# Kernel optimization log

Hardware: AMD Instinct MI355X
Metric: run time of the kernel (lower is better)

## Reference

```python
"""Hybrid bidirectional encoder layer (Hymba-style parallel head groups) applied to two request batches with shared weights.

Inputs:  x_prompt (BATCH, SEQ, D_MODEL), x_sample (DEC_BATCH, DEC_SEQ, D_MODEL), per-layer weights stacked on a leading DEPTH axis.
Outputs: (y_prompt (BATCH, SEQ, D_MODEL), y_sample (DEC_BATCH, DEC_SEQ, D_MODEL)).

Per layer:
  h = RMSNorm(x); one combined input projection -> [q_A | k_A | v_A | q_B | k_B | v_B]
  mixer A: LongNet mixture of dilated sliding-window attentions, (window, dilation) in (128,1),(512,4),(2048,16),
           keys at offsets +-d, +-2d, ... up to window/2 on each side plus self, taken by stride; the three results are
           merged with weights proportional to their softmax denominators. QK-norm, ALiBi on true distance.
  mixer B: banded grouped-query attention, |t-s| <= 128, learned per-head sink logit, QK-norm, ALiBi.
  each mixer output is RMS-normalised, concatenated and passed through one output projection; residual add.
  channel mixer: RMSNorm -> up-projection (gate|value) -> centred depthwise conv (width 3) -> SiLU(gate)*value -> down; residual add.
"""
import jax, jax.numpy as jnp
from jax import lax
import numpy as np

D_MODEL = 1024
BATCH = 1
SEQ = 16384
DEPTH = 1
DEC_BATCH = 16
DEC_SEQ = 2048

HEAD_DIM = 64
N_HEADS_A = 8
N_HEADS_B = 8
N_KV_B = 2
WIDTH_A = N_HEADS_A * HEAD_DIM
WIDTH_B = N_HEADS_B * HEAD_DIM
KV_WIDTH_B = N_KV_B * HEAD_DIM
MIX_WIDTH = WIDTH_A + WIDTH_B
IN_WIDTH = 3 * WIDTH_A + WIDTH_B + 2 * KV_WIDTH_B
DILATED_CONFIGS = ((128, 1), (512, 4), (2048, 16))
WINDOW_B = 128
D_FF = 2816
CONV_WIDTH = 3
EPS = 1e-6
NEG_INF = -1e30


def alibi_slopes():
    n = N_HEADS_A + N_HEADS_B
    h = np.arange(1, n + 1, dtype=np.float32)
    s = np.exp2(-8.0 * h / n).astype(np.float32)
    return jnp.asarray(s[N_HEADS_B:]), jnp.asarray(s[:N_HEADS_B])


def rms_norm(x, g):
    xf = x.astype(jnp.float32)
    y = xf * lax.rsqrt(jnp.mean(xf * xf, axis=-1, keepdims=True) + EPS)
    return (y * g.astype(jnp.float32)).astype(x.dtype)


def banded_attention(q, k, v, key_valid, radius, dist_scale, slopes, sink=None):
    """Bidirectional banded attention with |offset| <= radius, computed in blocks of size radius.
    q: (N, L, G, R, dh); k, v: (N, L, G, dh); key_valid: (N, L) bool; slopes: (G, R);
    dist_scale converts offsets to true token distance for ALiBi; sink: (G, R) or None.
    Returns out (N, L, G, R, dh) float32 and log-denominator lse (N, L, G, R) float32."""
    n, L, G, R, dh = q.shape
    blk = radius
    nb = -(-L // blk)
    pad = nb * blk - L
    q = jnp.pad(q, ((0, 0), (0, pad), (0, 0), (0, 0), (0, 0)))
    kv_pad = ((0, 0), (blk, pad + blk), (0, 0), (0, 0))
    k = jnp.pad(k, kv_pad)
    v = jnp.pad(v, kv_pad)
    valid = jnp.pad(key_valid, ((0, 0), (blk, pad + blk)))

    def windows(a):
        a = a.reshape((n, nb + 2, blk) + a.shape[2:])
        return jnp.concatenate([a[:, :-2], a[:, 1:-1], a[:, 2:]], axis=2)

    kw, vw, mw = windows(k), windows(v), windows(valid)
    qb = q.reshape(n, nb, blk, G, R, dh)
    s = jnp.einsum('nbqgrd,nbkgd->nbgrqk', qb, kw).astype(jnp.float32) * (dh ** -0.5)
    rel = jnp.arange(3 * blk)[None, :] - blk - jnp.arange(blk)[:, None]
    dist = jnp.abs(rel).astype(jnp.float32) * dist_scale
    s = s - slopes.astype(jnp.float32)[:, :, None, None] * dist
    allowed = (jnp.abs(rel) <= radius)[None, None, None, None] & mw[:, :, None, None, None, :]
    s = jnp.where(allowed, s, NEG_INF)
    m = jnp.max(s, axis=-1)
    if sink is not None:
        sk = sink.astype(jnp.float32)[None, None, :, :, None]
        m = jnp.maximum(m, sk)
    p = jnp.exp(s - m[..., None])
    denom = jnp.sum(p, axis=-1)
    if sink is not None:
        denom = denom + jnp.exp(sk - m)
    o = jnp.einsum('nbgrqk,nbkgd->nbqgrd', p.astype(v.dtype), vw).astype(jnp.float32)
    denom_t = jnp.transpose(denom, (0, 1, 4, 2, 3))
    m_t = jnp.transpose(m, (0, 1, 4, 2, 3))
    o = o / denom_t[..., None]
    lse = m_t + jnp.log(denom_t)
    o = o.reshape(n, nb * blk, G, R, dh)[:, :L]
    lse = lse.reshape(n, nb * blk, G, R)[:, :L]
    return o, lse


def dilated_attention(q, k, v, slopes):
    """Mixture of dilated sliding windows. q, k, v: (B, S, H, dh); slopes: (H,). Returns (B, S, H, dh) float32."""
    b, S, H, dh = q.shape
    outs, lses = [], []
    for window, d in DILATED_CONFIGS:
        radius = window // (2 * d)
        Sd = -(-S // d) * d
        pad = ((0, 0), (0, Sd - S), (0, 0), (0, 0))

        def split(a):
            a = a.reshape((b, Sd // d, d) + a.shape[2:])
            a = jnp.swapaxes(a, 1, 2)
            return a.reshape((b * d, Sd // d) + a.shape[3:])

        def merge(a):
            a = a.reshape((b, d, Sd // d) + a.shape[2:])
            a = jnp.swapaxes(a, 1, 2)
            return a.reshape((b, Sd) + a.shape[3:])[:, :S]

        valid = jnp.broadcast_to(jnp.arange(Sd) < S, (b, Sd))
        qs = split(jnp.pad(q, pad))[:, :, :, None]
        ks = split(jnp.pad(k, pad))
        vs = split(jnp.pad(v, pad))
        o, lse = banded_attention(qs, ks, vs, split(valid), radius, float(d), slopes[:, None])
        outs.append(merge(o[:, :, :, 0]))
        lses.append(merge(lse[:, :, :, 0]))
    w = jax.nn.softmax(jnp.stack(lses, axis=0), axis=0)
    return jnp.sum(w[..., None] * jnp.stack(outs, axis=0), axis=0)


def encoder_layer(x, norm1, w_in, q_norm_a, k_norm_a, q_norm_b, k_norm_b, sink_b,
                  out_norm_a, out_norm_b, w_out, norm2, w_up, conv_w, conv_b, w_down):
    b, S, _ = x.shape
    slopes_a, slopes_b = alibi_slopes()
    h = rms_norm(x, norm1)
    proj = h @ w_in
    cuts = [WIDTH_A, 2 * WIDTH_A, 3 * WIDTH_A, 3 * WIDTH_A + WIDTH_B, 3 * WIDTH_A + WIDTH_B + KV_WIDTH_B]
    qa, ka, va, qb, kb, vb = jnp.split(proj, cuts, axis=-1)

    qa = rms_norm(qa.reshape(b, S, N_HEADS_A, HEAD_DIM), q_norm_a)
    ka = rms_norm(ka.reshape(b, S, N_HEADS_A, HEAD_DIM), k_norm_a)
    va = va.reshape(b, S, N_HEADS_A, HEAD_DIM)
    ya = dilated_attention(qa, ka, va, slopes_a).astype(x.dtype).reshape(b, S, WIDTH_A)

    rep = N_HEADS_B // N_KV_B
    qb = rms_norm(qb.reshape(b, S, N_KV_B, rep, HEAD_DIM), q_norm_b)
    kb = rms_norm(kb.reshape(b, S, N_KV_B, HEAD_DIM), k_norm_b)
    vb = vb.reshape(b, S, N_KV_B, HEAD_DIM)
    valid = jnp.ones((b, S), dtype=bool)
    yb, _ = banded_attention(qb, kb, vb, valid, WINDOW_B, 1.0,
                             slopes_b.reshape(N_KV_B, rep), sink_b.reshape(N_KV_B, rep))
    yb = yb.astype(x.dtype).reshape(b, S, WIDTH_B)

    y = jnp.concatenate([rms_norm(ya, out_norm_a), rms_norm(yb, out_norm_b)], axis=-1)
    x = x + y @ w_out

    u = rms_norm(x, norm2) @ w_up
    half = CONV_WIDTH // 2
    up = jnp.pad(u, ((0, 0), (half, half), (0, 0)))
    c = conv_b
    for j in range(CONV_WIDTH):
        c = c + up[:, j:j + S] * conv_w[j]
    gate, val = jnp.split(c, 2, axis=-1)
    return x + (jax.nn.silu(gate) * val) @ w_down


def setup_inputs(seed: int = 0) -> dict:
    key = jax.random.key(seed)
    ks = jax.random.split(key, 20)
    f32 = jnp.float32

    def nrm(k, shape, scale):
        return jax.random.normal(k, shape, f32) * scale

    def gain(k, shape):
        return 1.0 + 0.02 * jax.random.normal(k, shape, f32)

    return {
        'x_prompt': nrm(ks[0], (BATCH, SEQ, D_MODEL), 1.0),
        'x_sample': nrm(ks[1], (DEC_BATCH, DEC_SEQ, D_MODEL), 1.0),
        'norm1': gain(ks[2], (DEPTH, D_MODEL)),
        'w_in': nrm(ks[3], (DEPTH, D_MODEL, IN_WIDTH), D_MODEL ** -0.5),
        'q_norm_a': gain(ks[4], (DEPTH, HEAD_DIM)),
        'k_norm_a': gain(ks[5], (DEPTH, HEAD_DIM)),
        'q_norm_b': gain(ks[6], (DEPTH, HEAD_DIM)),
        'k_norm_b': gain(ks[7], (DEPTH, HEAD_DIM)),
        'sink_b': nrm(ks[8], (DEPTH, N_HEADS_B), 0.1),
        'out_norm_a': gain(ks[9], (DEPTH, WIDTH_A)),
        'out_norm_b': gain(ks[10], (DEPTH, WIDTH_B)),
        'w_out': nrm(ks[11], (DEPTH, MIX_WIDTH, D_MODEL), MIX_WIDTH ** -0.5),
        'norm2': gain(ks[12], (DEPTH, D_MODEL)),
        'w_up': nrm(ks[13], (DEPTH, D_MODEL, 2 * D_FF), D_MODEL ** -0.5),
        'conv_w': nrm(ks[14], (DEPTH, CONV_WIDTH, 2 * D_FF), CONV_WIDTH ** -0.5),
        'conv_b': nrm(ks[15], (DEPTH, 2 * D_FF), 0.02),
        'w_down': nrm(ks[16], (DEPTH, D_FF, D_MODEL), D_FF ** -0.5),
    }


def reference(x_prompt, x_sample, norm1, w_in, q_norm_a, k_norm_a, q_norm_b, k_norm_b, sink_b,
              out_norm_a, out_norm_b, w_out, norm2, w_up, conv_w, conv_b, w_down):
    y_prompt = x_prompt
    y_sample = x_sample
    for l in range(DEPTH):
        layer_args = (norm1[l], w_in[l], q_norm_a[l], k_norm_a[l], q_norm_b[l], k_norm_b[l], sink_b[l],
                      out_norm_a[l], out_norm_b[l], w_out[l], norm2[l], w_up[l], conv_w[l], conv_b[l], w_down[l])
        y_prompt = encoder_layer(y_prompt, *layer_args)
        y_sample = encoder_layer(y_sample, *layer_args)
    return (y_prompt, y_sample)
```

## Files before the change

kernel.hip:

```cpp
#include <hip/hip_runtime.h>
#include <hip/hip_cooperative_groups.h>
#include <cstdio>
#include <cstdint>
namespace cg = cooperative_groups;
namespace pg8 {
#define PG8_LAS __attribute__((address_space(3)))
typedef unsigned short bf16_t;
typedef short bf16x8 __attribute__((ext_vector_type(8)));
typedef float f32x4 __attribute__((ext_vector_type(4)));
typedef unsigned u32x4 __attribute__((ext_vector_type(4)));
constexpr int BM = 256, BK = 64, HALF = 128, HTB = HALF * BK * 2  , STAGE_BYTES = 8 * HTB, NXCD = 8, WGM = 8;

__host__ __device__ __forceinline__ int lds_byte(int r, int c) { const int st = (r >> 4) * 2 + (c >> 5), rr = r & 15, cc = c & 31, ob = rr * 64 + cc * 2; return st * 1024 + (ob ^ (((ob >> 9) & 1) << 5)); }
__host__ __device__ __forceinline__ void stage_rc(int b, int& R, int& C) { const int st = b / 1024, sb = b % 1024, swz = sb ^ (((sb >> 9) & 1) << 5); R = (st >> 1) * 16 + swz / 64; C = (st & 1) * 32 + (swz % 64) / 2; }
__host__ __device__ __forceinline__ int perm32(int rho) { const int n = rho >> 4, i = rho & 15; return 8 * (i >> 2) + 4 * n + (i & 3); }

struct Unit { int pm, pn; };
struct Gemm { const bf16_t* A; const bf16_t* Bt; int M, N, K; int a_tile_rows; };

struct StaticOrder {
    int nM, nN, nwg, G, c;
    __host__ __device__ void init(int M, int N, int G_, int c_) { nM = M / BM; nN = N / BM; nwg = nM * nN; G = G_; c = c_; }
    __host__ __device__ bool next(int i, Unit& u) const {
        const long L = (long)i * G + c; if (L >= nwg) return false;
// ... 330 lines not shown
constexpr int RING_BYTES = 131072, XCH_OFF = RING_BYTES, MISC_OFF = XCH_OFF + 8192, LDS_BYTES = 147456;

#define LAS __attribute__((address_space(3)))
typedef unsigned short bf16;
typedef unsigned v4u __attribute__((ext_vector_type(4)));
typedef float f32x4 __attribute__((ext_vector_type(4)));
typedef float f32x16 __attribute__((ext_vector_type(16)));
typedef short bf16x8 __attribute__((ext_vector_type(8)));
typedef short s16x4 __attribute__((ext_vector_type(4)));
using pg8::cvtpk;
__device__ __forceinline__ float bf_lo(unsigned w) { return __uint_as_float(w << 16); }
__device__ __forceinline__ float bf_hi(unsigned w) { return __uint_as_float(w & 0xffff0000u); }
__device__ __forceinline__ float wave_sum(float v) {
#pragma unroll
    for (int o = 1; o < 64; o <<= 1) v += __shfl_xor(v, o);
    return v;
}
__device__ __forceinline__ float wave_max(float v) {
#pragma unroll
    for (int o = 1; o < 64; o <<= 1) v = fmaxf(v, __shfl_xor(v, o));
    return v;
}

#define GAS __attribute__((address_space(1)))
#define RLX_AGENT __ATOMIC_RELAXED, __HIP_MEMORY_SCOPE_AGENT
#define XB_TMO      128
#define XB_XCNT(j)  (256  + 64 * (j))
#define XB_XSUB(j)  (1280 + 64 * (j))
#define XB_XGEN(j)  (2304 + 64 * (j))
#define XB_TOP      3328
#define XB_TOPGEN   3392
#define XCD_BAR_WORDS 3456
#define XB_SPIN_CAP (1u << 18)

__device__ __forceinline__ unsigned xb_ld(unsigned* p)              { return __hip_atomic_load(p, __ATOMIC_RELAXED, __HIP_MEMORY_SCOPE_AGENT); }
__device__ __forceinline__ unsigned xb_add(unsigned* p, unsigned v) { return __hip_atomic_fetch_add(p, v, __ATOMIC_RELAXED, __HIP_MEMORY_SCOPE_AGENT); }
__device__ __forceinline__ unsigned xb_xcc_id() { return (unsigned)__builtin_amdgcn_s_getreg((3 << 11) | 20) & 0xFu; }
#define XB_SPIN(cond, bar) do { unsigned _sp = 0; while (cond) { __builtin_amdgcn_s_sleep(1); \
    if ((++_sp & 255u) == 0u) { if (xb_ld(&(bar)[XB_TMO])) break; if (_sp > XB_SPIN_CAP) { atomicAdd(&(bar)[XB_TMO], 1u); break; } } } } while (0)

struct XcdBarrier {
    unsigned* bar; unsigned x;
    volatile LAS unsigned* st;
};

__device__ __forceinline__ XcdBarrier xcd_barrier_post(unsigned* bar, volatile LAS unsigned* st) {
    XcdBarrier b; b.bar = bar; b.x = xb_xcc_id(); b.st = st;
    if (threadIdx.x == 0) (void)xb_add(&bar[XB_XCNT(b.x)], 1u);
    return b;
}
__device__ __forceinline__ void xcd_barrier_complete(unsigned* bar, unsigned x, unsigned& nloc, unsigned& nx) {
    const unsigned G = gridDim.x * gridDim.y * gridDim.z;
    unsigned sum, cnt, mine, sp = 0u;
    for (;;) {
        sum = 0u; cnt = 0u; mine = 0u;
#pragma unroll
        for (unsigned j = 0; j < 16; ++j) { const unsigned c = xb_ld(&bar[XB_XCNT(j)]); sum += c; cnt += (c > 0u) ? 1u : 0u; mine = (j == x) ? c : mine; }
        if (sum == G) break;
        __builtin_amdgcn_s_sleep(1);
        if ((++sp & 255u) == 0u) { if (xb_ld(&bar[XB_TMO])) break; if (sp > XB_SPIN_CAP) { atomicAdd(&bar[XB_TMO], 1u); break; } }
    }
    nloc = mine > 0u ? mine : 1u; nx = cnt > 0u ? cnt : 1u;
}

__device__ __forceinline__ void xcd_barrier(const XcdBarrier& b) {
    asm volatile("s_waitcnt vmcnt(0)" ::: "memory");
    __syncthreads();
    if (threadIdx.x == 0) {
        unsigned* bar = b.bar;
        __builtin_amdgcn_s_waitcnt(0);
        unsigned nloc = b.st[0], nx = b.st[1];
        if (nloc == 0u) { xcd_barrier_complete(bar, b.x, nloc, nx); b.st[0] = nloc; b.st[1] = nx; }
        const unsigned old = xb_add(&bar[XB_XSUB(b.x)], 1u);
        const unsigned gen = old / nloc;
        if (old + 1u == (gen + 1u) * nloc) {
            __builtin_amdgcn_fence(__ATOMIC_RELEASE, "agent");
            asm volatile("s_waitcnt vmcnt(0)" ::: "memory");
            const unsigned og = xb_add(&bar[XB_TOP], 1u);
            const unsigned tg = og / nx;
            if (og + 1u == (tg + 1u) * nx) xb_add(&bar[XB_TOPGEN], 1u);
            else XB_SPIN(xb_ld(&bar[XB_TOPGEN]) == tg, bar);
            __builtin_amdgcn_fence(__ATOMIC_ACQUIRE, "agent");
            xb_add(&bar[XB_XGEN(b.x)], 1u);
            asm volatile("s_waitcnt vmcnt(0)" ::: "memory");
        } else {
            XB_SPIN(xb_ld(&bar[XB_XGEN(b.x)]) == gen, bar);
            __builtin_amdgcn_fence(__ATOMIC_ACQUIRE, "agent");
            asm volatile("s_waitcnt vmcnt(0)" ::: "memory");
        }
    }
    __syncthreads();
}

template <int MAP  >
__device__ __forceinline__ void p0_transpose_item(const float* W, int K, int N, bf16* WT, const float* kgain, LAS float* scr, int item, int lane) {
    const int nblk = N / 32, kb = item / nblk, nb = item % nblk, k0 = 64 * kb, n0 = 32 * nb;
#pragma unroll 8
    for (int i = 0; i < 32; ++i) { const int kk = 2 * i + (lane >> 5); float v = W[(size_t)(k0 + kk) * N + n0 + (lane & 31)]; if (kgain) v *= kgain[k0 + kk]; scr[kk * 33 + (lane & 31)] = v; }
    asm volatile("s_waitcnt lgkmcnt(0)" ::: "memory");
    const int c = lane & 7;
    int r0 = n0;
    if (MAP == 2) { const int hs = n0 >> 6; r0 = 256 * (hs >> 2) + 128 * ((n0 >> 5) & 1) + 32 * (hs & 3); }
    if (MAP == 1) r0 = n0 < DFF ? ((n0 >> 7) * 256 + (n0 & 127)) : ((((n0 - DFF) >> 7) * 256) + 128 + ((n0 - DFF) & 127));
#pragma unroll
    for (int j = 0; j < 4; ++j) { const int n = (lane >> 3) + 8 * j; const LAS float* s = scr + (8 * c) * 33 + n;
        v4u o; o.x = cvtpk(s[0 * 33], s[1 * 33]); o.y = cvtpk(s[2 * 33], s[3 * 33]); o.z = cvtpk(s[4 * 33], s[5 * 33]); o.w = cvtpk(s[6 * 33], s[7 * 33]);
        *(v4u*)(WT + (size_t)(r0 + n) * K + k0 + 8 * c) = o; }
    asm volatile("s_waitcnt lgkmcnt(0)" ::: "memory");
}
__device__ __forceinline__ void rows4_to_bf16(const float* xrow, bf16* orow, float* ssq, int lane) {
    f32x4 v[4][4]; float s[4];
#pragma unroll
    for (int k = 0; k < 4; ++k)
#pragma unroll
        for (int j = 0; j < 4; ++j) v[k][j] = ((const f32x4*)(xrow + (size_t)k * DM) + lane)[64 * j];
#pragma unroll
    for (int k = 0; k < 4; ++k) { s[k] = 0.f;
#pragma unroll
        for (int j = 0; j < 4; ++j) s[k] += (v[k][j].x * v[k][j].x + v[k][j].y * v[k][j].y) + (v[k][j].z * v[k][j].z + v[k][j].w * v[k][j].w);
        unsigned long long* o8 = (unsigned long long*)(orow + (size_t)k * DM) + lane;
#pragma unroll
        for (int j = 0; j < 4; ++j) o8[64 * j] = (unsigned long long)cvtpk(v[k][j].x, v[k][j].y) | ((unsigned long long)cvtpk(v[k][j].z, v[k][j].w) << 32); }
#pragma unroll
    for (int o = 1; o < 64; o <<= 1) {
#pragma unroll
        for (int k = 0; k < 4; ++k) s[k] += __shfl_xor(s[k], o); }
    if (lane < 4) ssq[lane] = lane == 0 ? s[0] : lane == 1 ? s[1] : lane == 2 ? s[2] : s[3];
}

template <int NKEYS, int NTHR>
__device__ __forceinline__ void stage_load(v4u (&kr)[NKEYS * 8 / NTHR], v4u (&vr)[NKEYS * 8 / NTHR], const bf16* kbase, const bf16* vbase, int tok0, int dshift, int kidx0, int Ls, int t) {
    constexpr int NIT = NKEYS * 8 / NTHR;
    const int c = t & 7;
#pragma unroll
    for (int it = 0; it < NIT; ++it) { const int rho = (it * NTHR + t) >> 3, kidx = kidx0 + rho; const bool ok = (unsigned)kidx < (unsigned)Ls;
        const size_t off = (size_t)(tok0 + ((ok ? kidx : 0) << dshift)) * 64 + 8 * c;
        kr[it] = *(const v4u*)(kbase + off); vr[it] = *(const v4u*)(vbase + off); }
}
template <int NKEYS, int NTHR>
__device__ __forceinline__ void stage_write(const v4u (&kr)[NKEYS * 8 / NTHR], const v4u (&vr)[NKEYS * 8 / NTHR], LAS unsigned char* Kl, LAS unsigned char* Vl, int t) {
    constexpr int NIT = NKEYS * 8 / NTHR;
    const int c = t & 7;
#pragma unroll
    for (int it = 0; it < NIT; ++it) { const int rho = (it * NTHR + t) >> 3;
        *(LAS v4u*)(Kl + rho * 128 + 16 * (c ^ ((rho >> 1) & 7))) = kr[it];
        *(LAS v4u*)(Vl + (c >> 2) * (NKEYS * 64) + rho * 64 + (c & 3) * 16) = vr[it]; }
}
__device__ __forceinline__ void load_q_raw(v4u (&raw)[4], const bf16* qrow, int lane) {
#pragma unroll
    for (int d0 = 0; d0 < 4; ++d0) raw[d0] = *(const v4u*)(qrow + 16 * d0 + 8 * (lane >> 5));
}
typedef short v4i16_t __attribute__((ext_vector_type(4)));
__device__ __forceinline__ s16x4 vtr(const LAS unsigned char* p) { return __builtin_bit_cast(s16x4, __builtin_amdgcn_ds_read_tr16_b64_v4i16((LAS v4i16_t*)p)); }
template <int R, bool BAND, bool EDGE, bool SAFE>
__device__ __forceinline__ void attn_tile(const bf16x8 (&kf)[4], unsigned vaddr, int vhs, int j, int kidx_t0, int Ls, const bf16x8 (&qf)[4], float base, float nslope, float negM, f32x16 (&o)[2], float& l, int hi) {
    s16x4 vl[4], vh[4];
    asm volatile("ds_read_b64_tr_b16 %0, %8\n\tds_read_b64_tr_b16 %1, %8 offset:512\n\tds_read_b64_tr_b16 %2, %8 offset:1024\n\tds_read_b64_tr_b16 %3, %8 offset:1536\n\t"
                 "ds_read_b64_tr_b16 %4, %9\n\tds_read_b64_tr_b16 %5, %9 offset:512\n\tds_read_b64_tr_b16 %6, %9 offset:1024\n\tds_read_b64_tr_b16 %7, %9 offset:1536"
                 : "=&v"(vl[0]), "=&v"(vh[0]), "=&v"(vl[1]), "=&v"(vh[1]), "=&v"(vl[2]), "=&v"(vh[2]), "=&v"(vl[3]), "=&v"(vh[3]) : "v"(vaddr), "v"(vaddr + (unsigned)vhs) : "memory");
    f32x16 s = {0.f, 0.f, 0.f, 0.f, 0.f, 0.f, 0.f, 0.f, 0.f, 0.f, 0.f, 0.f, 0.f, 0.f, 0.f, 0.f};
#pragma unroll
    for (int d0 = 0; d0 < 4; ++d0) s = __builtin_amdgcn_mfma_f32_32x32x16_bf16(kf[d0], qf[d0], s, 0, 0, 0);
    if (SAFE) {
#pragma unroll
        for (int r = 0; r < 16; ++r) s[r] += negM; }
    const float basej = base + (float)(32 * j);
    float pr[16];
#pragma unroll
    for (int r = 0; r < 16; ++r) { const float relf = basej + (float)((r & 3) + 8 * (r >> 2));
        float p = __builtin_amdgcn_exp2f(__builtin_fmaf(__builtin_fabsf(relf), nslope, s[r]));
        if (BAND) p = (__builtin_fabsf(relf) <= (float)R) ? p : 0.f;
        if (EDGE) { const int kidx = kidx_t0 + 32 * j + (r & 3) + 8 * (r >> 2) + 4 * hi; p = ((unsigned)kidx < (unsigned)Ls) ? p : 0.f; }
        l += p; pr[r] = p; }
    v4u w0, w1; w0.x = cvtpk(pr[0], pr[1]); w0.y = cvtpk(pr[2], pr[3]); w0.z = cvtpk(pr[4], pr[5]); w0.w = cvtpk(pr[6], pr[7]);
    w1.x = cvtpk(pr[8], pr[9]); w1.y = cvtpk(pr[10], pr[11]); w1.z = cvtpk(pr[12], pr[13]); w1.w = cvtpk(pr[14], pr[15]);
    const bf16x8 pa0 = __builtin_bit_cast(bf16x8, w0), pa1 = __builtin_bit_cast(bf16x8, w1);
    asm volatile("s_waitcnt lgkmcnt(0)" : "+v"(vl[0]), "+v"(vh[0]), "+v"(vl[1]), "+v"(vh[1]), "+v"(vl[2]), "+v"(vh[2]), "+v"(vl[3]), "+v"(vh[3]) :: "memory");
#pragma unroll
    for (int dh = 0; dh < 2; ++dh)
#pragma unroll
        for (int s2 = 0; s2 < 2; ++s2) { const s16x4 lo = vl[2 * dh + s2], h4 = vh[2 * dh + s2];
            const bf16x8 vf = (bf16x8){lo[0], lo[1], lo[2], lo[3], h4[0], h4[1], h4[2], h4[3]};
            o[dh] = __builtin_amdgcn_mfma_f32_32x32x16_bf16(vf, s2 ? pa1 : pa0, o[dh], 0, 0, 0); }
}
template <int NT, int R, bool SAFE>
__device__ __forceinline__ void attn_task(const LAS unsigned char* Kl, const LAS unsigned char* Vl, int vhs, int row0, int kidx_t0, int Ls, const bf16x8 (&qf)[4], float slope2, float negM, f32x16 (&o)[2], float& l, int lane) {
    const int q = lane & 31, hi = lane >> 5;
    const unsigned va0 = (unsigned)(uintptr_t)(Vl + row0 * 64 + (4 * hi + ((lane & 15) >> 2)) * 64 + (16 * ((lane >> 4) & 1) + 4 * (lane & 3)) * 2);
    const int sw = (q >> 1) & 7;
    const LAS unsigned char* kp0 = Kl + (row0 + q) * 128 + 16 * ((0 + hi) ^ sw); const LAS unsigned char* kp1 = Kl + (row0 + q) * 128 + 16 * ((2 + hi) ^ sw);
    const LAS unsigned char* kp2 = Kl + (row0 + q) * 128 + 16 * ((4 + hi) ^ sw); const LAS unsigned char* kp3 = Kl + (row0 + q) * 128 + 16 * ((6 + hi) ^ sw);
    float base = (float)(4 * hi - R - q); asm volatile("" : "+v"(base));
    const float nslope = -slope2;
#define LOADK(dst, jj) do { dst[0] = *(const LAS bf16x8*)(kp0 + (jj) * 4096); dst[1] = *(const LAS bf16x8*)(kp1 + (jj) * 4096); dst[2] = *(const LAS bf16x8*)(kp2 + (jj) * 4096); dst[3] = *(const LAS bf16x8*)(kp3 + (jj) * 4096); } while (0)
    bf16x8 kf[4];
    if ((unsigned)kidx_t0 < (unsigned)Ls) { LOADK(kf, 0); attn_tile<R, true, false, SAFE>(kf, va0, vhs, 0, kidx_t0, Ls, qf, base, nslope, negM, o, l, hi); }
#pragma unroll 1
    for (int j = 1; j < NT - 1; ++j) {
        if ((unsigned)(kidx_t0 + 32 * j) < (unsigned)Ls) {
            LOADK(kf, j);
            attn_tile<R, false, false, SAFE>(kf, va0 + j * 2048, vhs, j, kidx_t0, Ls, qf, base, nslope, negM, o, l, hi); }
    }
    if ((unsigned)(kidx_t0 + 32 * (NT - 1)) < (unsigned)Ls) { LOADK(kf, NT - 1); attn_tile<R, true, false, SAFE>(kf, va0 + (NT - 1) * 2048, vhs, NT - 1, kidx_t0, Ls, qf, base, nslope, negM, o, l, hi); }
#undef LOADK
}
__device__ __forceinline__ void store_partial(const f32x16 (&o)[2], float l, bf16* OBuf, float* LB, int tokq0, int dshift, int h, int lane) {
    const int hi = lane >> 5, q = lane & 31; const size_t row = (size_t)h * M + (size_t)(tokq0 + (q << dshift));
    l += __shfl_xor(l, 32);
    if (hi == 0) LB[row] = l;
    bf16* p = OBuf + row * 64 + 4 * hi;
#pragma unroll
    for (int dh = 0; dh < 2; ++dh)
#pragma unroll
        for (int g = 0; g < 4; ++g) { unsigned long long w = (unsigned long long)cvtpk(o[dh][4 * g], o[dh][4 * g + 1]) | ((unsigned long long)cvtpk(o[dh][4 * g + 2], o[dh][4 * g + 3]) << 32);
            *(unsigned long long*)(p + 32 * dh + 8 * g) = w; }
}
struct AUnit { int tok0, dshift, Ls, cc, h, c; };
__device__ __forceinline__ AUnit decode_a(int su) {
    AUnit a; const int sidx = su / 48, k = su % 48, blk = sidx >> 3; a.h = sidx & 7; a.c = 2 - (k >> 4); a.dshift = 2 * a.c; const int kk = k & 15;
    int seq0, S, bis; if (blk < 8) { seq0 = 0; S = 16384; bis = blk; } else { seq0 = MP + 2048 * (blk - 8); S = 2048; bis = 0; }
    a.Ls = S >> a.dshift; const int lcpb = 4 - a.dshift  , res = kk >> lcpb; a.cc = (bis << lcpb) + (kk & ((1 << lcpb) - 1)); a.tok0 = seq0 + res; return a;
}
struct BUnit { int seq0, S, lcb, g2; };
__device__ __forceinline__ BUnit decode_b(int u) {
    BUnit b; b.g2 = u / 768; const int cb = u % 768;
    if (cb < 256) { b.seq0 = 0; b.S = 16384; b.lcb = cb; } else { b.seq0 = MP + 2048 * ((cb - 256) >> 5); b.S = 2048; b.lcb = (cb - 256) & 31; } return b;
}

#define LDS_BAR() asm volatile("s_waitcnt lgkmcnt(0)\n\ts_barrier" ::: "memory")
#define xp (args.in[0])
#define xs (args.in[1])
#define norm1 (args.in[2])
#define w_in (args.in[3])
#define qna (args.in[4])
#define kna (args.in[5])
#define qnb (args.in[6])
#define knb (args.in[7])
#define sinkb (args.in[8])
#define ona (args.in[9])
#define onb (args.in[10])
#define w_out (args.in[11])
#define norm2 (args.in[12])
#define w_up (args.in[13])
#define conv_w (args.in[14])
#define conv_b (args.in[15])
#define w_down (args.in[16])
#define out (args.dout)
#define SSQ ((float*)(args.ws + WS_SSQ))
#define SSQ1 ((float*)(args.ws + WS_SSQ1))
#define WIN ((bf16*)(args.ws + WS_WIN))
#define WOUT ((bf16*)(args.ws + WS_WOUT))
#define WUP ((bf16*)(args.ws + WS_WUP))
#define WDN ((bf16*)(args.ws + WS_WDN))
#define XN ((bf16*)(args.ws + WS_XN) + DM)
#define PROJ ((bf16*)(args.ws + WS_PROJ))
#define Y ((bf16*)(args.ws + WS_PROJ))
#define OA ((bf16*)(args.ws + WS_OA))
#define OB ((bf16*)args.dout)
#define HB ((bf16*)(args.ws + WS_H))
#define LA ((float*)(args.ws + WS_LA))
#define LBp ((float*)(args.ws + WS_LA) + 3 * (size_t)M * 8)
struct Args { const float* in[17]; float* dout; unsigned char* ws; };
__global__ void __launch_bounds__(NWAVES * 64, 2) fwd_megakernel(Args args) {
    extern __shared__ __attribute__((aligned(16))) unsigned char lds_raw[];
    cg::grid_group grid = cg::this_grid();
    LAS unsigned char* lds = (LAS unsigned char*)lds_raw;
    const int tid = threadIdx.x, lane = tid & 63, wave = __builtin_amdgcn_readfirstlane(tid >> 6);
    const int G = gridDim.x, bx = blockIdx.x;
    if (tid < 2) ((LAS unsigned*)(lds + MISC_OFF))[tid] = 0u;
    const int gw = bx * NWAVES + wave, NGW = G * NWAVES;
    __syncthreads();
    XcdBarrier bar = xcd_barrier_post((unsigned*)(args.ws + WS_BAR), (volatile LAS unsigned*)(lds + MISC_OFF));
    if (args.ws == nullptr) grid.sync();

    {
        LAS float* scr = (LAS float*)(lds + wave * 16384);
        constexpr int I_IN = (DM / 64) * (INW / 32), I_OUT = (DM / 64) * (DM / 32), I_UP = (DM / 64) * (UPW / 32), I_DN = (DFF / 64) * (DM / 32);
        for (int it = gw; it < I_IN + I_OUT + I_UP + I_DN; it += NGW) {
            int r = it;
            if (r < I_IN) { p0_transpose_item<2>(w_in, DM, INW, WIN, norm1, scr, r, lane); continue; } r -= I_IN;
            if (r < I_OUT) { p0_transpose_item<0>(w_out, DM, DM, WOUT, nullptr, scr, r, lane); continue; } r -= I_OUT;
            if (r < I_UP) { p0_transpose_item<1>(w_up, DM, UPW, WUP, norm2, scr, r, lane); continue; } r -= I_UP;
            p0_transpose_item<0>(w_down, DFF, DM, WDN, nullptr, scr, r, lane);
        }
        for (int m = gw * 4; m < M; m += NGW * 4) rows4_to_bf16(m < MP ? xp + (size_t)m * DM : xs + (size_t)(m - MP) * DM, XN + (size_t)m * DM, SSQ1 + m, lane);
        for (int i = bx * 512 + tid; i < M; i += G * 512) SSQ[i] = 0.f;
    }
    xcd_barrier(bar);

    {
        pg8::Gemm g{XN, WIN, M, INW, DM, 256}; pg8::StaticOrder S; S.init(M, INW, G, bx);
        pg8::EpiProj E{PROJ, SSQ1, qna, kna, qnb, knb};
        pg8::gemm_phase<pg8::EpiProj, pg8::StaticOrder, PG8_ALIGN, PG8_SP2>(lds, g, S, E);
    }
    xcd_barrier(bar);

    {
        const float gqa = fabsf(qna[lane]), gka = fabsf(kna[lane]);
        const float boundA = __builtin_bit_cast(float, __builtin_amdgcn_readfirstlane(__builtin_bit_cast(int, 8.0f * wave_max(gqa) * wave_max(gka) * LOG2E)));
        const float negMa = boundA > 40.f ? -boundA : 0.f;
        {
            const int half = wave >> 2, w4 = wave & 3, th = tid & 255;
            LAS unsigned char* Kl = lds + half * 65536; LAS unsigned char* Vl = Kl + 32768;
            const int ubase = (G == 256) ? (bx & 7) * 576 + (bx >> 3) : bx, ustep = (G == 256) ? 32 : G, uend = (G == 256) ? (bx & 7) * 576 + 576 : 4608;
            v4u kr[8], vr[8], qraw[4]; AUnit nx = decode_a(2 * ubase + half);
            if (ubase < uend) { stage_load<256, 256>(kr, vr, PROJ + (size_t)(8 + nx.h) * M * 64, PROJ + (size_t)(16 + nx.h) * M * 64, nx.tok0, nx.dshift, 128 * nx.cc - 64, nx.Ls, th);
                load_q_raw(qraw, PROJ + ((size_t)nx.h * M + (nx.tok0 + ((128 * nx.cc + 32 * w4 + (lane & 31)) << nx.dshift))) * 64, lane); }
            for (int u = ubase; u < uend; u += ustep) {
                const AUnit a = nx;
                LDS_BAR();
                stage_write<256, 256>(kr, vr, Kl, Vl, th);
                bf16x8 qf[4];
#pragma unroll
                for (int d0 = 0; d0 < 4; ++d0) qf[d0] = __builtin_bit_cast(bf16x8, qraw[d0]);
                LDS_BAR();
                if (u + ustep < uend) { nx = decode_a(2 * (u + ustep) + half);
                    stage_load<256, 256>(kr, vr, PROJ + (size_t)(8 + nx.h) * M * 64, PROJ + (size_t)(16 + nx.h) * M * 64, nx.tok0, nx.dshift, 128 * nx.cc - 64, nx.Ls, th);
                    load_q_raw(qraw, PROJ + ((size_t)nx.h * M + (nx.tok0 + ((128 * nx.cc + 32 * w4 + (lane & 31)) << nx.dshift))) * 64, lane); }
                const int iq0 = 128 * a.cc + 32 * w4;
                f32x16 o[2]; float l = 0.f;
#pragma unroll
                for (int r = 0; r < 16; ++r) { o[0][r] = 0.f; o[1][r] = 0.f; }
                const float slope2 = __builtin_amdgcn_exp2f(-0.5f * (float)(a.h + 9) + (float)a.dshift) * LOG2E;
                if (__builtin_expect(negMa != 0.f, 0)) attn_task<5, 64, true>(Kl, Vl, 256 * 64, 32 * w4, iq0 - 64, a.Ls, qf, slope2, negMa, o, l, lane);
                else attn_task<5, 64, false>(Kl, Vl, 256 * 64, 32 * w4, iq0 - 64, a.Ls, qf, slope2, 0.f, o, l, lane);
                asm volatile("s_nop 15\n\ts_nop 7" ::: "memory");
                store_partial(o, l, OA + (size_t)a.c * M * 512, LA + (size_t)a.c * M * 8, a.tok0 + (iq0 << a.dshift), a.dshift, a.h, lane);
            }
        }
        const float gqb = fabsf(qnb[lane]), gkb = fabsf(knb[lane]);
        const float boundB = __builtin_bit_cast(float, __builtin_amdgcn_readfirstlane(__builtin_bit_cast(int, 8.0f * wave_max(gqb) * wave_max(gkb) * LOG2E)));
        const float negMb = boundB > 40.f ? -boundB : 0.f;
        {
            LAS unsigned char* Kb = lds; LAS unsigned char* Vb = lds + 40960;
            const int ubase = (G == 256) ? (bx & 7) * 192 + (bx >> 3) : bx, ustep = (G == 256) ? 32 : G, uend = (G == 256) ? (bx & 7) * 192 + 192 : 1536;
            v4u kr[5], vr[5], qraw[4]; BUnit nx = decode_b(ubase);
            if (ubase < uend) { stage_load<320, 512>(kr, vr, PROJ + (size_t)(32 + nx.g2) * M * 64, PROJ + (size_t)(34 + nx.g2) * M * 64, nx.seq0, 0, 64 * nx.lcb - 128, nx.S, tid);
                load_q_raw(qraw, PROJ + ((size_t)(24 + 4 * nx.g2 + (wave >> 1)) * M + (nx.seq0 + 64 * nx.lcb + 32 * (wave & 1) + (lane & 31))) * 64, lane); }
            for (int u = ubase; u < uend; u += ustep) {
                const BUnit b = nx;
                LDS_BAR();
                stage_write<320, 512>(kr, vr, Kb, Vb, tid);
                bf16x8 qf[4];
#pragma unroll
                for (int d0 = 0; d0 < 4; ++d0) qf[d0] = __builtin_bit_cast(bf16x8, qraw[d0]);
                LDS_BAR();
                if (u + ustep < uend) { nx = decode_b(u + ustep);
                    stage_load<320, 512>(kr, vr, PROJ + (size_t)(32 + nx.g2) * M * 64, PROJ + (size_t)(34 + nx.g2) * M * 64, nx.seq0, 0, 64 * nx.lcb - 128, nx.S, tid);
                    load_q_raw(qraw, PROJ + ((size_t)(24 + 4 * nx.g2 + (wave >> 1)) * M + (nx.seq0 + 64 * nx.lcb + 32 * (wave & 1) + (lane & 31))) * 64, lane); }
                const int hb = 4 * b.g2 + (wave >> 1), iq0 = 64 * b.lcb + 32 * (wave & 1);
                f32x16 o[2]; float l = 0.f;
#pragma unroll
                for (int r = 0; r < 16; ++r) { o[0][r] = 0.f; o[1][r] = 0.f; }
                const float slope2 = __builtin_amdgcn_exp2f(-0.5f * (float)(hb + 1)) * LOG2E;
                if (__builtin_expect(negMb != 0.f, 0)) attn_task<9, 128, true>(Kb, Vb, 320 * 64, 32 * (wave & 1), iq0 - 128, b.S, qf, slope2, negMb, o, l, lane);
                else attn_task<9, 128, false>(Kb, Vb, 320 * 64, 32 * (wave & 1), iq0 - 128, b.S, qf, slope2, 0.f, o, l, lane);
                asm volatile("s_nop 15\n\ts_nop 7" ::: "memory");
                store_partial(o, l, OB, LBp, b.seq0 + iq0, 0, hb, lane);
            }
        }
        xcd_barrier(bar);
        {
            const int hh = lane >> 3;
            const float sinkterm = __builtin_amdgcn_exp2f(sinkb[hh] * LOG2E + negMb);
            const f32x4 ga0 = *(const f32x4*)(ona + 8 * lane), ga1 = *(const f32x4*)(ona + 8 * lane + 4), gb0 = *(const f32x4*)(onb + 8 * lane), gb1 = *(const f32x4*)(onb + 8 * lane + 4);
            for (int m0 = gw * 4; m0 < M; m0 += NGW * 4) {
                v4u wa[4][3], wb[4]; float la[4], lb[4];
#pragma unroll
                for (int k = 0; k < 4; ++k) { const int m = m0 + k; la[k] = 0.f;
#pragma unroll
                    for (int c = 0; c < 3; ++c) { wa[k][c] = *(const v4u*)(OA + (((size_t)c * 8 + hh) * M + m) * 64 + 8 * (lane & 7)); la[k] += LA[((size_t)c * 8 + hh) * M + m]; }
                    wb[k] = *(const v4u*)(OB + ((size_t)hh * M + m) * 64 + 8 * (lane & 7)); lb[k] = LBp[(size_t)hh * M + m] + sinkterm; }
                float ya[4][8], yb[4][8], sa[4], sb[4];
#pragma unroll
                for (int k = 0; k < 4; ++k) { const float ia = 1.0f / la[k], ib = 1.0f / lb[k];
                    ya[k][0] = (bf_lo(wa[k][0].x) + bf_lo(wa[k][1].x) + bf_lo(wa[k][2].x)) * ia; ya[k][1] = (bf_hi(wa[k][0].x) + bf_hi(wa[k][1].x) + bf_hi(wa[k][2].x)) * ia;
                    ya[k][2] = (bf_lo(wa[k][0].y) + bf_lo(wa[k][1].y) + bf_lo(wa[k][2].y)) * ia; ya[k][3] = (bf_hi(wa[k][0].y) + bf_hi(wa[k][1].y) + bf_hi(wa[k][2].y)) * ia;
                    ya[k][4] = (bf_lo(wa[k][0].z) + bf_lo(wa[k][1].z) + bf_lo(wa[k][2].z)) * ia; ya[k][5] = (bf_hi(wa[k][0].z) + bf_hi(wa[k][1].z) + bf_hi(wa[k][2].z)) * ia;
                    ya[k][6] = (bf_lo(wa[k][0].w) + bf_lo(wa[k][1].w) + bf_lo(wa[k][2].w)) * ia; ya[k][7] = (bf_hi(wa[k][0].w) + bf_hi(wa[k][1].w) + bf_hi(wa[k][2].w)) * ia;
                    yb[k][0] = bf_lo(wb[k].x) * ib; yb[k][1] = bf_hi(wb[k].x) * ib; yb[k][2] = bf_lo(wb[k].y) * ib; yb[k][3] = bf_hi(wb[k].y) * ib;
                    yb[k][4] = bf_lo(wb[k].z) * ib; yb[k][5] = bf_hi(wb[k].z) * ib; yb[k][6] = bf_lo(wb[k].w) * ib; yb[k][7] = bf_hi(wb[k].w) * ib;
                    sa[k] = 0.f; sb[k] = 0.f;
#pragma unroll
                    for (int i = 0; i < 8; ++i) { sa[k] += ya[k][i] * ya[k][i]; sb[k] += yb[k][i] * yb[k][i]; } }
#pragma unroll
                for (int o = 1; o < 64; o <<= 1) {
#pragma unroll
                    for (int k = 0; k < 4; ++k) { sa[k] += __shfl_xor(sa[k], o); sb[k] += __shfl_xor(sb[k], o); } }
#pragma unroll
                for (int k = 0; k < 4; ++k) { const int m = m0 + k;
                    const float ra = __builtin_amdgcn_rsqf(sa[k] * (1.f / 512.f) + EPS), rb = __builtin_amdgcn_rsqf(sb[k] * (1.f / 512.f) + EPS);
                    v4u oa, ob;
                    oa.x = cvtpk(ya[k][0] * ra * ga0.x, ya[k][1] * ra * ga0.y); oa.y = cvtpk(ya[k][2] * ra * ga0.z, ya[k][3] * ra * ga0.w); oa.z = cvtpk(ya[k][4] * ra * ga1.x, ya[k][5] * ra * ga1.y); oa.w = cvtpk(ya[k][6] * ra * ga1.z, ya[k][7] * ra * ga1.w);
                    ob.x = cvtpk(yb[k][0] * rb * gb0.x, yb[k][1] * rb * gb0.y); ob.y = cvtpk(yb[k][2] * rb * gb0.z, yb[k][3] * rb * gb0.w); ob.z = cvtpk(yb[k][4] * rb * gb1.x, yb[k][5] * rb * gb1.y); ob.w = cvtpk(yb[k][6] * rb * gb1.z, yb[k][7] * rb * gb1.w);
                    *(v4u*)(Y + (size_t)m * DM + 8 * lane) = oa; *(v4u*)(Y + (size_t)m * DM + 512 + 8 * lane) = ob; }
            }
        }
    }
    xcd_barrier(bar);

    {
        pg8::Gemm g{Y, WOUT, M, DM, DM, 256}; pg8::StaticOrder S; S.init(M, DM, G, bx);
        pg8::EpiOut E{XN, SSQ};
        pg8::gemm_phase<pg8::EpiOut, pg8::StaticOrder, PG8_ALIGN, PG8_SP2>(lds, g, S, E);
    }
    xcd_barrier(bar);

    {
        pg8::Gemm g{XN - DM, WUP, UP_TILES_M * 256, UPW, DM, 254}; pg8::StaticOrder S; S.init(UP_TILES_M * 256, UPW, G, bx);
        pg8::EpiUp E{HB, SSQ, conv_w, conv_b, (LAS float*)(lds + XCH_OFF)};
        pg8::gemm_phase<pg8::EpiUp, pg8::StaticOrder, true, PG8_SP2>(lds, g, S, E);
    }
    xcd_barrier(bar);

    {
        pg8::Gemm g{HB, WDN, M, DM, DFF, 256}; pg8::StaticOrder S; S.init(M, DM, G, bx);
        pg8::EpiDown E{XN, out};
        pg8::gemm_phase<pg8::EpiDown, pg8::StaticOrder, PG8_ALIGN, PG8_SP2>(lds, g, S, E);
    }
}

#undef out
#undef xp
#undef xs
extern "C" void kernel_launch(void* const* d_in, const int* in_sizes, int n_in, void* d_out, int out_size, void* d_ws, size_t ws_size, hipStream_t stream) {
    static int grid = 0;
    if (grid == 0) {
        if (n_in != 17 || out_size != M * DM || ws_size < WS_END) { fprintf(stderr, "kernel_launch: unexpected shapes (n_in %d out %d ws %zu)\n", n_in, out_size, ws_size); grid = -1; return; }
        int dev = 0, cus = 0, per_cu = 0;
        hipGetDevice(&dev); hipDeviceGetAttribute(&cus, hipDeviceAttributeMultiprocessorCount, dev);
        if (hipFuncSetAttribute((const void*)fwd_megakernel, hipFuncAttributeMaxDynamicSharedMemorySize, LDS_BYTES) != hipSuccess) { fprintf(stderr, "kernel_launch: hipFuncSetAttribute failed\n"); grid = -1; return; }
        if (hipOccupancyMaxActiveBlocksPerMultiprocessor(&per_cu, (const void*)fwd_megakernel, NWAVES * 64, LDS_BYTES) != hipSuccess || per_cu < 1) { fprintf(stderr, "kernel_launch: occupancy query says %d\n", per_cu); per_cu = 1; }
        (void)hipGetLastError();
        grid = cus;
        fprintf(stderr, "kernel_launch: grid %d (per_cu %d)\n", grid, per_cu);
    }
    if (grid < 0) return;
    Args a{};
    for (int i = 0; i < 17; ++i) a.in[i] = (const float*)d_in[i];
    a.dout = (float*)d_out; a.ws = (unsigned char*)d_ws;
    void* kargs[] = {&a};
    if (hipMemsetAsync((char*)d_ws + WS_BAR, 0, XCD_BAR_WORDS * 4, stream) != hipSuccess) { fprintf(stderr, "kernel_launch: hipMemsetAsync failed\n"); return; }
    hipError_t e = hipLaunchCooperativeKernel((const void*)fwd_megakernel, dim3(grid), dim3(NWAVES * 64), kargs, LDS_BYTES, stream);
    if (e != hipSuccess) fprintf(stderr, "kernel_launch: cooperative launch failed: %s\n", hipGetErrorString(e));
}
```

Before: 1.540 ms.

## Precompute ALiBi bias and band mask into LDS table as MFMA accumulator init

Builds a per-unit LDS table of ALiBi bias (plus overflow offset and band mask as -inf) and loads it as the initial MFMA accumulator, removing per-element abs/fma/select work from the softmax inner loop and unifying edge and interior tiles. It also rewrites the partial-output store to use permlane32_swap so each lane writes 16-byte vectors instead of 8-byte ones. The cost is extra LDS reads per tile, table construction each unit, and reliance on LDS regions (XCH_OFF, offset 81920) being free.

```diff
diff --git a/kernel.hip b/kernel.hip
--- a/kernel.hip
+++ b/kernel.hip
@@ -506,26 +506,23 @@
 }
 typedef short v4i16_t __attribute__((ext_vector_type(4)));
 __device__ __forceinline__ s16x4 vtr(const LAS unsigned char* p) { return __builtin_bit_cast(s16x4, __builtin_amdgcn_ds_read_tr16_b64_v4i16((LAS v4i16_t*)p)); }
-template <int R, bool BAND, bool EDGE, bool SAFE>
-__device__ __forceinline__ void attn_tile(const bf16x8 (&kf)[4], unsigned vaddr, int vhs, int j, int kidx_t0, int Ls, const bf16x8 (&qf)[4], float base, float nslope, float negM, f32x16 (&o)[2], float& l, int hi) {
+template <int R, int CS>
+__device__ __forceinline__ void build_bias_table(LAS float* tab, float nslope, float negM, int t, int nthr) {
+    for (int idx = t; idx < 4 * CS; idx += nthr) { const int k = idx / CS, m = idx - k * CS, rel = m + k - (R + 32); const int ar = rel < 0 ? -rel : rel;
+        tab[idx] = ar <= R ? __builtin_fmaf((float)ar, nslope, negM) : -__builtin_inff(); }
+}
+__device__ __forceinline__ void attn_tile(const bf16x8 (&kf)[4], const LAS float* tb, unsigned vaddr, int vhs, const bf16x8 (&qf)[4], f32x16 (&o)[2], float& l) {
     s16x4 vl[4], vh[4];
     asm volatile("ds_read_b64_tr_b16 %0, %8\n\tds_read_b64_tr_b16 %1, %8 offset:512\n\tds_read_b64_tr_b16 %2, %8 offset:1024\n\tds_read_b64_tr_b16 %3, %8 offset:1536\n\t"
                  "ds_read_b64_tr_b16 %4, %9\n\tds_read_b64_tr_b16 %5, %9 offset:512\n\tds_read_b64_tr_b16 %6, %9 offset:1024\n\tds_read_b64_tr_b16 %7, %9 offset:1536"
                  : "=&v"(vl[0]), "=&v"(vh[0]), "=&v"(vl[1]), "=&v"(vh[1]), "=&v"(vl[2]), "=&v"(vh[2]), "=&v"(vl[3]), "=&v"(vh[3]) : "v"(vaddr), "v"(vaddr + (unsigned)vhs) : "memory");
-    f32x16 s = {0.f, 0.f, 0.f, 0.f, 0.f, 0.f, 0.f, 0.f, 0.f, 0.f, 0.f, 0.f, 0.f, 0.f, 0.f, 0.f};
+    const f32x4 c0 = *(const LAS f32x4*)(tb), c1 = *(const LAS f32x4*)(tb + 8), c2 = *(const LAS f32x4*)(tb + 16), c3 = *(const LAS f32x4*)(tb + 24);
+    f32x16 s = {c0[0], c0[1], c0[2], c0[3], c1[0], c1[1], c1[2], c1[3], c2[0], c2[1], c2[2], c2[3], c3[0], c3[1], c3[2], c3[3]};
 #pragma unroll
     for (int d0 = 0; d0 < 4; ++d0) s = __builtin_amdgcn_mfma_f32_32x32x16_bf16(kf[d0], qf[d0], s, 0, 0, 0);
-    if (SAFE) {
-#pragma unroll
-        for (int r = 0; r < 16; ++r) s[r] += negM; }
-    const float basej = base + (float)(32 * j);
     float pr[16];
 #pragma unroll
-    for (int r = 0; r < 16; ++r) { const float relf = basej + (float)((r & 3) + 8 * (r >> 2));
-        float p = __builtin_amdgcn_exp2f(__builtin_fmaf(__builtin_fabsf(relf), nslope, s[r]));
-        if (BAND) p = (__builtin_fabsf(relf) <= (float)R) ? p : 0.f;
-        if (EDGE) { const int kidx = kidx_t0 + 32 * j + (r & 3) + 8 * (r >> 2) + 4 * hi; p = ((unsigned)kidx < (unsigned)Ls) ? p : 0.f; }
-        l += p; pr[r] = p; }
+    for (int r = 0; r < 16; ++r) { const float p = __builtin_amdgcn_exp2f(s[r]); l += p; pr[r] = p; }
     v4u w0, w1; w0.x = cvtpk(pr[0], pr[1]); w0.y = cvtpk(pr[2], pr[3]); w0.z = cvtpk(pr[4], pr[5]); w0.w = cvtpk(pr[6], pr[7]);
     w1.x = cvtpk(pr[8], pr[9]); w1.y = cvtpk(pr[10], pr[11]); w1.z = cvtpk(pr[12], pr[13]); w1.w = cvtpk(pr[14], pr[15]);
     const bf16x8 pa0 = __builtin_bit_cast(bf16x8, w0), pa1 = __builtin_bit_cast(bf16x8, w1);
@@ -537,37 +534,39 @@
             const bf16x8 vf = (bf16x8){lo[0], lo[1], lo[2], lo[3], h4[0], h4[1], h4[2], h4[3]};
             o[dh] = __builtin_amdgcn_mfma_f32_32x32x16_bf16(vf, s2 ? pa1 : pa0, o[dh], 0, 0, 0); }
 }
-template <int NT, int R, bool SAFE>
-__device__ __forceinline__ void attn_task(const LAS unsigned char* Kl, const LAS unsigned char* Vl, int vhs, int row0, int kidx_t0, int Ls, const bf16x8 (&qf)[4], float slope2, float negM, f32x16 (&o)[2], float& l, int lane) {
+template <int NT, int CS>
+__device__ __forceinline__ void attn_task(const LAS unsigned char* Kl, const LAS unsigned char* Vl, int vhs, int row0, int kidx_t0, int Ls, const bf16x8 (&qf)[4], const LAS float* tab, f32x16 (&o)[2], float& l, int lane) {
     const int q = lane & 31, hi = lane >> 5;
     const unsigned va0 = (unsigned)(uintptr_t)(Vl + row0 * 64 + (4 * hi + ((lane & 15) >> 2)) * 64 + (16 * ((lane >> 4) & 1) + 4 * (lane & 3)) * 2);
     const int sw = (q >> 1) & 7;
     const LAS unsigned char* kp0 = Kl + (row0 + q) * 128 + 16 * ((0 + hi) ^ sw); const LAS unsigned char* kp1 = Kl + (row0 + q) * 128 + 16 * ((2 + hi) ^ sw);
     const LAS unsigned char* kp2 = Kl + (row0 + q) * 128 + 16 * ((4 + hi) ^ sw); const LAS unsigned char* kp3 = Kl + (row0 + q) * 128 + 16 * ((6 + hi) ^ sw);
-    float base = (float)(4 * hi - R - q); asm volatile("" : "+v"(base));
-    const float nslope = -slope2;
+    int b = 32 - q + 4 * hi; asm volatile("" : "+v"(b));
+    const LAS float* tb0 = tab + (b & 3) * CS + (b & ~3);
 #define LOADK(dst, jj) do { dst[0] = *(const LAS bf16x8*)(kp0 + (jj) * 4096); dst[1] = *(const LAS bf16x8*)(kp1 + (jj) * 4096); dst[2] = *(const LAS bf16x8*)(kp2 + (jj) * 4096); dst[3] = *(const LAS bf16x8*)(kp3 + (jj) * 4096); } while (0)
     bf16x8 kf[4];
-    if ((unsigned)kidx_t0 < (unsigned)Ls) { LOADK(kf, 0); attn_tile<R, true, false, SAFE>(kf, va0, vhs, 0, kidx_t0, Ls, qf, base, nslope, negM, o, l, hi); }
 #pragma unroll 1
-    for (int j = 1; j < NT - 1; ++j) {
+    for (int j = 0; j < NT; ++j) {
         if ((unsigned)(kidx_t0 + 32 * j) < (unsigned)Ls) {
             LOADK(kf, j);
-            attn_tile<R, false, false, SAFE>(kf, va0 + j * 2048, vhs, j, kidx_t0, Ls, qf, base, nslope, negM, o, l, hi); }
-    }
-    if ((unsigned)(kidx_t0 + 32 * (NT - 1)) < (unsigned)Ls) { LOADK(kf, NT - 1); attn_tile<R, true, false, SAFE>(kf, va0 + (NT - 1) * 2048, vhs, NT - 1, kidx_t0, Ls, qf, base, nslope, negM, o, l, hi); }
+            attn_tile(kf, tb0 + 32 * j, va0 + j * 2048, vhs, qf, o, l); }
+    }
 #undef LOADK
 }
 __device__ __forceinline__ void store_partial(const f32x16 (&o)[2], float l, bf16* OBuf, float* LB, int tokq0, int dshift, int h, int lane) {
     const int hi = lane >> 5, q = lane & 31; const size_t row = (size_t)h * M + (size_t)(tokq0 + (q << dshift));
     l += __shfl_xor(l, 32);
     if (hi == 0) LB[row] = l;
-    bf16* p = OBuf + row * 64 + 4 * hi;
+    bf16* p = OBuf + row * 64 + 8 * hi;
 #pragma unroll
     for (int dh = 0; dh < 2; ++dh)
 #pragma unroll
-        for (int g = 0; g < 4; ++g) { unsigned long long w = (unsigned long long)cvtpk(o[dh][4 * g], o[dh][4 * g + 1]) | ((unsigned long long)cvtpk(o[dh][4 * g + 2], o[dh][4 * g + 3]) << 32);
-            *(unsigned long long*)(p + 32 * dh + 8 * g) = w; }
+        for (int t = 0; t < 2; ++t) { const int ge = 2 * t, go = 2 * t + 1;
+            const unsigned x0 = cvtpk(o[dh][4 * ge], o[dh][4 * ge + 1]), x1 = cvtpk(o[dh][4 * ge + 2], o[dh][4 * ge + 3]);
+            const unsigned y0 = cvtpk(o[dh][4 * go], o[dh][4 * go + 1]), y1 = cvtpk(o[dh][4 * go + 2], o[dh][4 * go + 3]);
+            const auto r0 = __builtin_amdgcn_permlane32_swap(x0, y0, false, false), r1 = __builtin_amdgcn_permlane32_swap(x1, y1, false, false);
+            v4u w; w.x = r0[0]; w.y = r1[0]; w.z = r0[1]; w.w = r1[1];
+            *(v4u*)(p + 32 * dh + 16 * t) = w; }
 }
 struct AUnit { int tok0, dshift, Ls, cc, h, c; };
 __device__ __forceinline__ AUnit decode_a(int su) {
@@ -656,6 +655,7 @@
         {
             const int half = wave >> 2, w4 = wave & 3, th = tid & 255;
             LAS unsigned char* Kl = lds + half * 65536; LAS unsigned char* Vl = Kl + 32768;
+            LAS float* tabA = (LAS float*)(lds + XCH_OFF);
             const int ubase = (G == 256) ? (bx & 7) * 576 + (bx >> 3) : bx, ustep = (G == 256) ? 32 : G, uend = (G == 256) ? (bx & 7) * 576 + 576 : 4608;
             v4u kr[8], vr[8], qraw[4]; AUnit nx = decode_a(2 * ubase + half);
             if (ubase < uend) { stage_load<256, 256>(kr, vr, PROJ + (size_t)(8 + nx.h) * M * 64, PROJ + (size_t)(16 + nx.h) * M * 64, nx.tok0, nx.dshift, 128 * nx.cc - 64, nx.Ls, th);
@@ -664,6 +664,7 @@
                 const AUnit a = nx;
                 LDS_BAR();
                 stage_write<256, 256>(kr, vr, Kl, Vl, th);
+                build_bias_table<64, 208>(tabA, -__builtin_amdgcn_exp2f(-0.5f * (float)(a.h + 9) + (float)a.dshift) * LOG2E, negMa, tid, 512);
                 bf16x8 qf[4];
 #pragma unroll
                 for (int d0 = 0; d0 < 4; ++d0) qf[d0] = __builtin_bit_cast(bf16x8, qraw[d0]);
@@ -675,9 +676,7 @@
                 f32x16 o[2]; float l = 0.f;
 #pragma unroll
                 for (int r = 0; r < 16; ++r) { o[0][r] = 0.f; o[1][r] = 0.f; }
-                const float slope2 = __builtin_amdgcn_exp2f(-0.5f * (float)(a.h + 9) + (float)a.dshift) * LOG2E;
-                if (__builtin_expect(negMa != 0.f, 0)) attn_task<5, 64, true>(Kl, Vl, 256 * 64, 32 * w4, iq0 - 64, a.Ls, qf, slope2, negMa, o, l, lane);
-                else attn_task<5, 64, false>(Kl, Vl, 256 * 64, 32 * w4, iq0 - 64, a.Ls, qf, slope2, 0.f, o, l, lane);
+                attn_task<5, 208>(Kl, Vl, 256 * 64, 32 * w4, iq0 - 64, a.Ls, qf, tabA, o, l, lane);
                 asm volatile("s_nop 15\n\ts_nop 7" ::: "memory");
                 store_partial(o, l, OA + (size_t)a.c * M * 512, LA + (size_t)a.c * M * 8, a.tok0 + (iq0 << a.dshift), a.dshift, a.h, lane);
             }
@@ -687,6 +686,7 @@
         const float negMb = boundB > 40.f ? -boundB : 0.f;
         {
             LAS unsigned char* Kb = lds; LAS unsigned char* Vb = lds + 40960;
+            LAS float* tabB = (LAS float*)(lds + 81920);
             const int ubase = (G == 256) ? (bx & 7) * 192 + (bx >> 3) : bx, ustep = (G == 256) ? 32 : G, uend = (G == 256) ? (bx & 7) * 192 + 192 : 1536;
             v4u kr[5], vr[5], qraw[4]; BUnit nx = decode_b(ubase);
             if (ubase < uend) { stage_load<320, 512>(kr, vr, PROJ + (size_t)(32 + nx.g2) * M * 64, PROJ + (size_t)(34 + nx.g2) * M * 64, nx.seq0, 0, 64 * nx.lcb - 128, nx.S, tid);
@@ -695,6 +695,7 @@
                 const BUnit b = nx;
                 LDS_BAR();
                 stage_write<320, 512>(kr, vr, Kb, Vb, tid);
+                build_bias_table<128, 336>(tabB + (tid >> 7) * (4 * 336), -__builtin_amdgcn_exp2f(-0.5f * (float)(4 * b.g2 + (tid >> 7) + 1)) * LOG2E, negMb, tid & 127, 128);
                 bf16x8 qf[4];
 #pragma unroll
                 for (int d0 = 0; d0 < 4; ++d0) qf[d0] = __builtin_bit_cast(bf16x8, qraw[d0]);
@@ -706,9 +707,7 @@
                 f32x16 o[2]; float l = 0.f;
 #pragma unroll
                 for (int r = 0; r < 16; ++r) { o[0][r] = 0.f; o[1][r] = 0.f; }
-                const float slope2 = __builtin_amdgcn_exp2f(-0.5f * (float)(hb + 1)) * LOG2E;
-                if (__builtin_expect(negMb != 0.f, 0)) attn_task<9, 128, true>(Kb, Vb, 320 * 64, 32 * (wave & 1), iq0 - 128, b.S, qf, slope2, negMb, o, l, lane);
-                else attn_task<9, 128, false>(Kb, Vb, 320 * 64, 32 * (wave & 1), iq0 - 128, b.S, qf, slope2, 0.f, o, l, lane);
+                attn_task<9, 336>(Kb, Vb, 320 * 64, 32 * (wave & 1), iq0 - 128, b.S, qf, tabB + (wave >> 1) * (4 * 336), o, l, lane);
                 asm volatile("s_nop 15\n\ts_nop 7" ::: "memory");
                 store_partial(o, l, OB, LBp, b.seq0 + iq0, 0, hb, lane);
             }
```

Result: no change. 1.525 ms (-1.0%).
